# Kernel tuning notes

Hardware: AMD Instinct MI355X
Metric: run time of the kernel (lower is better)

## Reference

```python
import jax, jax.numpy as jnp
from jax import lax

D_MODEL = 1024
BATCH = 8
SEQ = 2048
DEPTH = 2

CTX_LEN = 256
GRID_W = 64
N_MOD = 9
D_FF = 2816
EPS = 1e-6
A_HEADS = 4
A_HEAD_DIM = 128
A_WIDTH = A_HEADS * A_HEAD_DIM
MLSTM_CHUNK = 128
CONV_W = 3
B_GROUPS = 4
B_GROUP_DIM = 128
B_WIDTH = B_GROUPS * B_GROUP_DIM
SGU_CHUNK = 128
EVEN_IN = 4 * A_WIDTH + 4 * A_HEADS + 2 * B_WIDTH
EVEN_MIX = A_WIDTH + B_WIDTH
C_HEADS = 16
C_KV_HEADS = 4
C_GROUP = C_HEADS // C_KV_HEADS
C_HEAD_DIM = 64
WINDOW = 128
ATTN_BLOCK = 128
ODD_QKV = (C_HEADS + 2 * C_KV_HEADS) * C_HEAD_DIM
ROPE_BASE = 10000.0
N_EVEN = (DEPTH + 1) // 2
N_ODD = DEPTH // 2


f32 = jnp.float32


def _rms_norm(t):
    tf = t.astype(f32)
    return (tf * lax.rsqrt(jnp.mean(tf * tf, axis=-1, keepdims=True) + EPS)).astype(t.dtype)


def _modulation(s, w, b):
    m = s @ w + b
    return m.reshape(s.shape[0], N_MOD, 1, D_MODEL)


def _modulate(h, shift, scale):
    return _rms_norm(h) * (1.0 + scale) + shift


def _swiglu(h, w_in, w_out):
    g, u = jnp.split(h @ w_in, 2, axis=-1)
    return (jax.nn.silu(g) * u) @ w_out


def _axial_rope_tables(T):
    rows = T // GRID_W
    row, col = jnp.meshgrid(jnp.arange(rows), jnp.arange(GRID_W), indexing='ij')
    n_freq = C_HEAD_DIM // 4
    inv = ROPE_BASE ** (-jnp.arange(n_freq, dtype=f32) / n_freq)
    ang = jnp.concatenate([row.reshape(-1, 1).astype(f32) * inv,
                           col.reshape(-1, 1).astype(f32) * inv], axis=-1)
    return jnp.cos(ang), jnp.sin(ang)


def _apply_rope(t, cos, sin):
    x1, x2 = t[..., 0::2], t[..., 1::2]
    cs = cos[None, :, None, :].astype(t.dtype)
    sn = sin[None, :, None, :].astype(t.dtype)
    return jnp.stack([x1 * cs - x2 * sn, x1 * sn + x2 * cs], axis=-1).reshape(t.shape)


def _centred_depthwise_conv(x, w):
    C = x.shape[-1]
    return lax.conv_general_dilated(x, w[:, None, :].astype(x.dtype), window_strides=(1,),
                                    padding=[(CONV_W // 2, CONV_W // 2)],
                                    dimension_numbers=('NWC', 'WIO', 'NWC'),
                                    feature_group_count=C)


def _zero_state(B_):
    return (jnp.zeros((B_, A_HEADS, A_HEAD_DIM, A_HEAD_DIM), f32),
            jnp.zeros((B_, A_HEADS, A_HEAD_DIM), f32),
            jnp.zeros((B_, A_HEADS), f32))


def _mlstm_chunkwise(q, k, v, ig, lf, state):
    B_, H, T, d = q.shape
    L = MLSTM_CHUNK
    N = T // L
    q = q.reshape(B_, H, N, L, d)
    k = k.reshape(B_, H, N, L, d)
    v = v.reshape(B_, H, N, L, d)
    ig = ig.reshape(B_, H, N, L)
    b = jnp.cumsum(lf.reshape(B_, H, N, L), axis=-1)
    g = b[..., -1]
    a = g[..., None] - b + ig
    m_loc = jnp.max(a, axis=-1)
    w = jnp.exp(a - m_loc[..., None])
    C_loc = jnp.einsum('bhnl,bhnld,bhnle->bhnde', w, k, v)
    n_loc = jnp.einsum('bhnl,bhnld->bhnd', w, k)

    def step(carry, xs):
        C, n, m = carry
        g_j, m_loc_j, C_loc_j, n_loc_j = xs
        m_new = jnp.maximum(g_j + m, m_loc_j)
        dec = jnp.exp(g_j + m - m_new)
        add = jnp.exp(m_loc_j - m_new)
        C_new = dec[..., None, None] * C + add[..., None, None] * C_loc_j
        n_new = dec[..., None] * n + add[..., None] * n_loc_j
        return (C_new, n_new, m_new), (C, n, m)

    xs = (jnp.moveaxis(g, 2, 0), jnp.moveaxis(m_loc, 2, 0),
          jnp.moveaxis(C_loc, 2, 0), jnp.moveaxis(n_loc, 2, 0))
    final, (C_prev, n_prev, m_prev) = lax.scan(step, state, xs)
    C_prev = jnp.moveaxis(C_prev, 0, 2)
    n_prev = jnp.moveaxis(n_prev, 0, 2)
    m_prev = jnp.moveaxis(m_prev, 0, 2)

    e = b + m_prev[..., None]
    tril = jnp.tril(jnp.ones((L, L), dtype=bool))
    Dm = jnp.where(tril, b[..., :, None] - b[..., None, :] + ig[..., None, :], -jnp.inf)
    m_t = jnp.maximum(e, jnp.max(Dm, axis=-1))
    S = jnp.einsum('bhntd,bhnsd->bhnts', q, k) * jnp.exp(Dm - m_t[..., None])
    inter = jnp.exp(e - m_t)
    num = (jnp.einsum('bhnts,bhnse->bhnte', S, v)
           + inter[..., None] * jnp.einsum('bhntd,bhnde->bhnte', q, C_prev))
    den = jnp.sum(S, axis=-1) + inter * jnp.einsum('bhntd,bhnd->bhnt', q, n_prev)
    h = num / jnp.maximum(jnp.abs(den), jnp.exp(-m_t))[..., None]
    return h.reshape(B_, H, T, d), final


def _flip(ts):
    return tuple(jnp.flip(t, axis=2) for t in ts)


def _even_stream_inputs(n, w_in, conv_w, gate_b):
    B_, T, _ = n.shape
    p = n @ w_in
    qk, v, o, gates, uv = jnp.split(
        p, [2 * A_WIDTH, 3 * A_WIDTH, 4 * A_WIDTH, 4 * A_WIDTH + 4 * A_HEADS], axis=-1)
    q, k = jnp.split(jax.nn.silu(_centred_depthwise_conv(qk, conv_w)), 2, axis=-1)

    def heads(t):
        return t.reshape(B_, T, A_HEADS, A_HEAD_DIM).transpose(0, 2, 1, 3).astype(f32)

    q, k, v = heads(q), heads(k) * (A_HEAD_DIM ** -0.5), heads(v)
    gt = (gates.astype(f32) + gate_b.reshape(-1).astype(f32)).reshape(B_, T, 4, A_HEADS).transpose(2, 0, 3, 1)
    fwd = (gt[0], jax.nn.log_sigmoid(gt[1]))
    bwd = (gt[2], jax.nn.log_sigmoid(gt[3]))
    return (q, k, v), fwd, bwd, o, uv


def _spatial_gating(uv, norm_g, ws, sb):
    u, v = jnp.split(jax.nn.gelu(uv), 2, axis=-1)
    v = _rms_norm(v) * norm_g
    B_, T, _ = v.shape
    vb = v.reshape(B_, T // SGU_CHUNK, SGU_CHUNK, B_GROUPS, B_GROUP_DIM)
    mixed = jnp.einsum('gpq,bnqgc->bnpgc', ws, vb) + sb.T[:, :, None]
    return u * mixed.reshape(B_, T, B_WIDTH)


def _even_output(hsum, o, uv, mnorm, sgu_g, ws, sb, w_out):
    B_, H, T, d = hsum.shape
    hn = hsum * lax.rsqrt(jnp.mean(hsum * hsum, axis=-1, keepdims=True) + EPS) * mnorm[None, :, None, :].astype(f32)
    h_a = jax.nn.sigmoid(o) * hn.transpose(0, 2, 1, 3).reshape(B_, T, A_WIDTH).astype(o.dtype)
    h_b = _spatial_gating(uv, sgu_g, ws, sb)
    return jnp.concatenate([h_a, h_b], axis=-1) @ w_out


def _even_mixer(nx, nc, w_in, w_out, conv_w, gate_b, mnorm, sgu_g, ws, sb, need_ctx):
    qkv_c, fw_c, bw_c, o_c, uv_c = _even_stream_inputs(nc, w_in, conv_w, gate_b)
    qkv_x, fw_x, bw_x, o_x, uv_x = _even_stream_inputs(nx, w_in, conv_w, gate_b)
    zero = _zero_state(nx.shape[0])
    hc_f, st_f = _mlstm_chunkwise(*qkv_c, *fw_c, zero)
    hc_b, st_b = _mlstm_chunkwise(*_flip(qkv_c), *_flip(bw_c), zero)
    hx_f, _ = _mlstm_chunkwise(*qkv_x, *fw_x, st_f)
    hx_b, _ = _mlstm_chunkwise(*_flip(qkv_x), *_flip(bw_x), st_b)
    yx = _even_output(hx_f + jnp.flip(hx_b, axis=2), o_x, uv_x, mnorm, sgu_g, ws, sb, w_out)
    yc = None
    if need_ctx:
        yc = _even_output(hc_f + jnp.flip(hc_b, axis=2), o_c, uv_c, mnorm, sgu_g, ws, sb, w_out)
    return yx, yc


def _softmax_with_sink(sink, *scores):
    ref = scores[0]
    s0 = jnp.broadcast_to(sink[None, :, :, None, None].astype(f32), ref.shape[:-1] + (1,))
    p = jax.nn.softmax(jnp.concatenate([s0] + [s.astype(f32) for s in scores], axis=-1), axis=-1)
    parts = []
    off = 1
    for s in scores:
        parts.append(p[..., off:off + s.shape[-1]])
        off += s.shape[-1]
    return parts


def _window_attention(q, k, v, kc, vc, sink):
    B_, T, _, _ = q.shape
    nb = T // ATTN_BLOCK
    scale = C_HEAD_DIM ** -0.5
    qb = (q * scale).reshape(B_, nb, ATTN_BLOCK, C_KV_HEADS, C_GROUP, C_HEAD_DIM).transpose(1, 0, 2, 3, 4, 5)
    pad = ((0, 0), (ATTN_BLOCK, ATTN_BLOCK), (0, 0), (0, 0))
    kp, vp = jnp.pad(k, pad), jnp.pad(v, pad)
    offs = jnp.arange(ATTN_BLOCK)
    band_offs = jnp.arange(3 * ATTN_BLOCK) - ATTN_BLOCK

    def block(args):
        qj, j = args
        start = j * ATTN_BLOCK
        kj = lax.dynamic_slice_in_dim(kp, start, 3 * ATTN_BLOCK, axis=1)
        vj = lax.dynamic_slice_in_dim(vp, start, 3 * ATTN_BLOCK, axis=1)
        qpos = start + offs
        kpos = start + band_offs
        valid = (jnp.abs(qpos[:, None] - kpos[None, :]) <= WINDOW) & (kpos[None, :] >= 0) & (kpos[None, :] < T)
        s_band = jnp.where(valid, jnp.einsum('bqhgd,bkhd->bhgqk', qj, kj).astype(f32), -jnp.inf)
        s_ctx = jnp.einsum('bqhgd,bkhd->bhgqk', qj, kc)
        p_ctx, p_band = _softmax_with_sink(sink, s_ctx, s_band)
        return (jnp.einsum('bhgqk,bkhd->bqhgd', p_ctx.astype(vc.dtype), vc)
                + jnp.einsum('bhgqk,bkhd->bqhgd', p_band.astype(vj.dtype), vj))

    out = lax.map(block, (qb, jnp.arange(nb)))
    return out.transpose(1, 0, 2, 3, 4, 5).reshape(B_, T, C_HEADS * C_HEAD_DIM)


def _context_attention(qc, kc, vc, sink):
    B_, Tc = qc.shape[:2]
    q = (qc * (C_HEAD_DIM ** -0.5)).reshape(B_, Tc, C_KV_HEADS, C_GROUP, C_HEAD_DIM)
    (p,) = _softmax_with_sink(sink, jnp.einsum('bqhgd,bkhd->bhgqk', q, kc))
    return jnp.einsum('bhgqk,bkhd->bqhgd', p.astype(vc.dtype), vc).reshape(B_, Tc, C_HEADS * C_HEAD_DIM)


def _odd_mixer(nx, nc, w_qkv, w_out, sink, cos, sin, need_ctx):
    B_, T, _ = nx.shape
    Tc = nc.shape[1]
    qdim = C_HEADS * C_HEAD_DIM
    kvdim = C_KV_HEADS * C_HEAD_DIM
    q, k, v = jnp.split(nx @ w_qkv, [qdim, qdim + kvdim], axis=-1)
    q = _apply_rope(q.reshape(B_, T, C_HEADS, C_HEAD_DIM), cos, sin)
    k = _apply_rope(k.reshape(B_, T, C_KV_HEADS, C_HEAD_DIM), cos, sin)
    v = v.reshape(B_, T, C_KV_HEADS, C_HEAD_DIM)
    kc, vc = jnp.split(nc @ w_qkv[:, qdim:], 2, axis=-1)
    kc = kc.reshape(B_, Tc, C_KV_HEADS, C_HEAD_DIM)
    vc = vc.reshape(B_, Tc, C_KV_HEADS, C_HEAD_DIM)
    sink = sink.reshape(C_KV_HEADS, C_GROUP)
    yx = _window_attention(q, k, v, kc, vc, sink) @ w_out
    yc = None
    if need_ctx:
        qc = (nc @ w_qkv[:, :qdim]).reshape(B_, Tc, C_HEADS, C_HEAD_DIM)
        yc = _context_attention(qc, kc, vc, sink) @ w_out
    return yx, yc


def setup_inputs(seed: int = 0) -> dict:
    key = jax.random.key(seed)
    ks = jax.random.split(key, 20)
    D = D_MODEL

    def nrm(k, shape, scale):
        return jax.random.normal(k, shape, jnp.float32) * scale
# ... rest of the reference not shown
```

## Files before the change

### kernel.hip

```cpp
#include <hip/hip_runtime.h>
#include <hip/hip_cooperative_groups.h>
#include <cstdio>
#include <cstdint>
namespace cg = cooperative_groups;
namespace pg8 {
#define PG8_LAS __attribute__((address_space(3)))
typedef unsigned short bf16_t;
typedef short bf16x8 __attribute__((ext_vector_type(8)));
typedef float f32x4 __attribute__((ext_vector_type(4)));
typedef unsigned u32x4 __attribute__((ext_vector_type(4)));
constexpr int BM = 256, BK = 64, HALF = 128, HTB = HALF * BK * 2  , STAGE_BYTES = 8 * HTB, NXCD = 8, WGM = 8;

__host__ __device__ __forceinline__ int lds_byte(int r, int c) { const int st = (r >> 4) * 2 + (c >> 5), rr = r & 15, cc = c & 31, ob = rr * 64 + cc * 2; return st * 1024 + (ob ^ (((ob >> 9) & 1) << 5)); }
__host__ __device__ __forceinline__ void stage_rc(int b, int& R, int& C) { const int st = b / 1024, sb = b % 1024, swz = sb ^ (((sb >> 9) & 1) << 5); R = (st >> 1) * 16 + swz / 64; C = (st & 1) * 32 + (swz % 64) / 2; }
__host__ __device__ __forceinline__ int perm32(int rho) { const int n = rho >> 4, i = rho & 15; return 8 * (i >> 2) + 4 * n + (i & 3); }

struct Unit { int pm, pn, k0, nt; };
struct Gemm { const bf16_t* A; const bf16_t* Bt; int M, N, K; };

struct StaticOrder {
    int nM, nN, nwg, G, c, ntf;
    __host__ __device__ void init(int M, int N, int G_, int c_, int K_) { nM = M / BM; nN = N / BM; nwg = nM * nN; G = G_; c = c_; ntf = K_ / BK; }
    __host__ __device__ __forceinline__ bool next(int i, Unit& u) const {
        const long L = (long)i * G + c; if (L >= nwg) return false;
// ... 631 lines not shown
#pragma unroll
                        for (int reg = 0; reg < 4; ++reg) { const int t = 16 * wid + 4 * q + reg;
                            const bool ok = dirc ? (s >= t) : (s <= t);
                            const float v = ok ? sacc[jb][reg] * __expf(rf[reg] + dm) : 0.f;
                            rs[reg] += v; Ss[t * LD + s] = f2bf(v); }
                    } else if (jb == zb) {
#pragma unroll
                        for (int reg = 0; reg < 4; ++reg) Ss[(16 * wid + 4 * q + reg) * LD + 16 * jb + r] = 0;
                    }
                }
#pragma unroll
                for (int reg = 0; reg < 4; ++reg) rs[reg] = row16_sum(rs[reg]);
            }
            {
                const int kh = widc >> 1;
                const f32x4 it4 = *(const LAS f32x4*)(inter + 16 * wid + 4 * q), qn4 = *(const LAS f32x4*)(qn + 16 * wid + 4 * q), en4 = *(const LAS f32x4*)(en + 16 * wid + 4 * q);
                bf16x8 qf[4];
#pragma unroll
                for (int ks = 0; ks < 4; ++ks) qf[ks] = ldsfrag(lds + OFF_Q + (16 * wid + r) * LDB + (32 * ks + 8 * q) * 2);
#pragma unroll
                for (int nt = 0; nt < 2; ++nt) {
                    f32x4 a1 = (f32x4){0.f, 0.f, 0.f, 0.f}, a2 = a1;
#pragma unroll
                    for (int ks = 0; ks < 4; ++ks) {
                        if (dirc ? (ks >= kh) : (ks <= kh)) a1 = mfma16(ldsfrag(lds + OFF_K + (16 * wid + r) * LDB + (32 * ks + 8 * q) * 2), ldsfrag(lds + OFF_VT + (16 * nt + r) * LDB + (32 * ks + 8 * q) * 2), a1);
                        a2 = mfma16(qf[ks], ldsfrag(lds + OFF_CT + (16 * nt + r) * LDB + (32 * ks + 8 * q) * 2), a2);
                    }
#pragma unroll
                    for (int reg = 0; reg < 4; ++reg) {
                        const int t = 16 * wid + 4 * q + reg;
                        const float den = rs[reg] + it4[reg] * qn4[reg];
                        const float hv = (a1[reg] + it4[reg] * a2[reg]) / fmaxf(fabsf(den), en4[reg]);
                        Hdir[((size_t)dir * MT + rbase + t) * 512 + h * 128 + es * 32 + 16 * nt + r] = f2bf(hv);
                    }
                }
            }
            asm volatile("" ::: "memory");
            if (ci + 1 < 18) MLSTM_PREFETCH(ci + 1);
            asm volatile("" ::: "memory");
            {
                bf16x8 kf[4];
#pragma unroll
                for (int ks = 0; ks < 4; ++ks) kf[ks] = ldsfrag(lds + OFF_KT + (16 * wid + r) * LDB + (32 * ks + 8 * q) * 2);
#pragma unroll
                for (int nt = 0; nt < 2; ++nt) {
                    Cacc[nt] = Cacc[nt] * dec;
#pragma unroll
                    for (int ks = 0; ks < 4; ++ks) Cacc[nt] = mfma16(kf[ks], ldsfrag(lds + OFF_VW + (16 * nt + r) * LDB + (32 * ks + 8 * q) * 2), Cacc[nt]);
                }
            }
            float nnew;
            {
                const int d = tid >> 2, part = tid & 3; float s = 0.f;
#pragma unroll
                for (int i = 0; i < 4; ++i) {
                    const u32x4 kv = *(const LAS u32x4*)(Kt + d * LD + part * 32 + i * 8);
                    const f32x4 w0 = *(const LAS f32x4*)(wl + part * 32 + i * 8), w1 = *(const LAS f32x4*)(wl + part * 32 + i * 8 + 4);
                    s += bflo(kv[0]) * w0[0] + bfhi(kv[0]) * w0[1] + bflo(kv[1]) * w0[2] + bfhi(kv[1]) * w0[3] + bflo(kv[2]) * w1[0] + bfhi(kv[2]) * w1[1] + bflo(kv[3]) * w1[2] + bfhi(kv[3]) * w1[3];
                }
                s += dppf<0xB1>(s); s += dppf<0x4E>(s);
                nnew = dec * nvec[d] + s;
            }
            __syncthreads();
#pragma unroll
            for (int nt = 0; nt < 2; ++nt) { u32x2 w; w.x = pk2(Cacc[nt][0], Cacc[nt][1]); w.y = pk2(Cacc[nt][2], Cacc[nt][3]); *(LAS u32x2*)(Ct + (16 * nt + r) * LD + 16 * wid + 4 * q) = w; }
            if ((tid & 3) == 0) nvec[tid >> 2] = nnew;
        }
        __syncthreads();
    }
}

__device__ __forceinline__ void sgu_phase(LAS unsigned char* lds, const bf16_t* P, const float* sgu_norm, const float* sgu_ws, const float* sgu_b, bf16_t* A1) {
    int tid_ = threadIdx.x; asm volatile("" : "+v"(tid_)); const int tid = tid_, lane = tid & 63, wid = __builtin_amdgcn_readfirstlane(tid >> 6), r = lane & 15, q = lane >> 4;
    constexpr int LD = 136, LDB = LD * 2, OFF_W = 0, OFF_V = 34816, OFF_R = 69632;
    LAS bf16_t* Ws = (LAS bf16_t*)(lds + OFF_W); LAS bf16_t* Vt = (LAS bf16_t*)(lds + OFF_V); LAS float* rstd = (LAS float*)(lds + OFF_R);
    for (int unit = (int)gridDim.x - 1 - (int)blockIdx.x; unit < 144; unit += gridDim.x) {
        const int n = unit % 18, b = unit / 18;
        const int rbase = n < 2 ? MX + b * CTXL + n * 128 : b * SEQ + (n - 2) * 128;
        {
            const int tok = tid >> 2, part = tid & 3; float ss = 0.f;
            const bf16_t* pv = P + (size_t)(rbase + tok) * NEV + 2560 + part * 128;
#pragma unroll 4
            for (int i = 0; i < 16; ++i) { const u32x4 w = *(const u32x4*)(pv + i * 8);
#pragma unroll
                for (int k = 0; k < 4; ++k) { const float a0 = gelu_tanh(bflo(w[k])), a1 = gelu_tanh(bfhi(w[k])); ss += a0 * a0 + a1 * a1; } }
            ss += dppf<0xB1>(ss); ss += dppf<0x4E>(ss);
            if (part == 0) rstd[tok] = 1.0f / sqrtf(ss * (1.f / 512.f) + EPS);
        }
#pragma unroll 1
        for (int g = 0; g < 4; ++g) {
#pragma unroll
            for (int it = 0; it < 4; ++it) { const int i = tid + NTHREADS * it; const int p = i >> 4, sg = i & 15;
                const float* wp = sgu_ws + ((size_t)g * 128 + p) * 128 + sg * 8; const f32x4 w0 = *(const f32x4*)wp, w1 = *(const f32x4*)(wp + 4);
                u32x4 o; o.x = pk2(w0[0], w0[1]); o.y = pk2(w0[2], w0[3]); o.z = pk2(w1[0], w1[1]); o.w = pk2(w1[2], w1[3]);
                *(LAS u32x4*)(Ws + p * LD + sg * 8) = o; }
            if (g == 0) __syncthreads();
#pragma unroll
            for (int it = 0; it < 4; ++it) { const int i = tid + NTHREADS * it; const int tq = i >> 4, sg = i & 15;
                const u32x4 w = *(const u32x4*)(P + (size_t)(rbase + tq) * NEV + 2560 + g * 128 + sg * 8);
                const float rq = rstd[tq];
                const f32x4 g0 = *(const f32x4*)(sgu_norm + g * 128 + sg * 8), g1 = *(const f32x4*)(sgu_norm + g * 128 + sg * 8 + 4);
                Vt[(sg * 8 + 0) * LD + tq] = f2bf(gelu_tanh(bflo(w[0])) * rq * g0[0]); Vt[(sg * 8 + 1) * LD + tq] = f2bf(gelu_tanh(bfhi(w[0])) * rq * g0[1]);
                Vt[(sg * 8 + 2) * LD + tq] = f2bf(gelu_tanh(bflo(w[1])) * rq * g0[2]); Vt[(sg * 8 + 3) * LD + tq] = f2bf(gelu_tanh(bfhi(w[1])) * rq * g0[3]);
                Vt[(sg * 8 + 4) * LD + tq] = f2bf(gelu_tanh(bflo(w[2])) * rq * g1[0]); Vt[(sg * 8 + 5) * LD + tq] = f2bf(gelu_tanh(bfhi(w[2])) * rq * g1[1]);
                Vt[(sg * 8 + 6) * LD + tq] = f2bf(gelu_tanh(bflo(w[3])) * rq * g1[2]); Vt[(sg * 8 + 7) * LD + tq] = f2bf(gelu_tanh(bfhi(w[3])) * rq * g1[3]); }
            __syncthreads();
            {
                bf16x8 wf[4];
#pragma unroll
                for (int ks = 0; ks < 4; ++ks) wf[ks] = ldsfrag(lds + OFF_W + (16 * wid + r) * LDB + (32 * ks + 8 * q) * 2);
                const float sbp = sgu_b[g * 128 + 16 * wid + r];
                const size_t R = (size_t)(rbase + 16 * wid + r);
#pragma unroll
                for (int jb = 0; jb < 8; ++jb) {
                    f32x4 acc = (f32x4){0.f, 0.f, 0.f, 0.f};
#pragma unroll
                    for (int ks = 0; ks < 4; ++ks) acc = mfma16(ldsfrag(lds + OFF_V + (16 * jb + r) * LDB + (32 * ks + 8 * q) * 2), wf[ks], acc);
                    const u32x2 uu = *(const u32x2*)(P + R * NEV + 2048 + g * 128 + 16 * jb + 4 * q);
                    u32x2 w; w.x = pk2(gelu_tanh(bflo(uu.x)) * (acc[0] + sbp), gelu_tanh(bfhi(uu.x)) * (acc[1] + sbp)); w.y = pk2(gelu_tanh(bflo(uu.y)) * (acc[2] + sbp), gelu_tanh(bfhi(uu.y)) * (acc[3] + sbp));
                    *(u32x2*)(A1 + R * D + 512 + g * 128 + 16 * jb + 4 * q) = w;
                }
            }
            __syncthreads();
        }
    }
}

__device__ __forceinline__ void combine_phase(const bf16_t* Hdir, const bf16_t* P, const float* mnorm, bf16_t* A1) {
    int tid_ = threadIdx.x; asm volatile("" : "+v"(tid_)); const int tid = tid_, lane = tid & 63, wid = __builtin_amdgcn_readfirstlane(tid >> 6);
    for (int R = blockIdx.x * 8 + wid; R < MT; R += gridDim.x * 8) {
        const int col = lane * 8;
        const u32x4 h0 = *(const u32x4*)(Hdir + (size_t)R * 512 + col), h1 = *(const u32x4*)(Hdir + ((size_t)MT + R) * 512 + col);
        float a[8];
#pragma unroll
        for (int k = 0; k < 4; ++k) { a[2 * k] = bflo(h0[k]) + bflo(h1[k]); a[2 * k + 1] = bfhi(h0[k]) + bfhi(h1[k]); }
        float ss = 0.f;
#pragma unroll
        for (int k = 0; k < 8; ++k) ss += a[k] * a[k];
        ss = row16_sum(ss);
        const float rstd = 1.0f / sqrtf(ss * (1.f / 128.f) + EPS);
        const f32x4 m0 = *(const f32x4*)(mnorm + col), m1 = *(const f32x4*)(mnorm + col + 4);
        const u32x4 ov = *(const u32x4*)(P + (size_t)R * NEV + 1536 + col);
        u32x4 w;
        w.x = pk2(sigmoid_f(bflo(ov[0])) * a[0] * rstd * m0[0], sigmoid_f(bfhi(ov[0])) * a[1] * rstd * m0[1]);
        w.y = pk2(sigmoid_f(bflo(ov[1])) * a[2] * rstd * m0[2], sigmoid_f(bfhi(ov[1])) * a[3] * rstd * m0[3]);
        w.z = pk2(sigmoid_f(bflo(ov[2])) * a[4] * rstd * m1[0], sigmoid_f(bfhi(ov[2])) * a[5] * rstd * m1[1]);
        w.w = pk2(sigmoid_f(bflo(ov[3])) * a[6] * rstd * m1[2], sigmoid_f(bfhi(ov[3])) * a[7] * rstd * m1[3]);
        *(u32x4*)(A1 + (size_t)R * D + col) = w;
    }
}

__device__ __forceinline__ void attn_phase(LAS unsigned char* lds, const bf16_t* QKV, const float* sink, bf16_t* A1) {
    int tid_ = threadIdx.x; asm volatile("" : "+v"(tid_)); const int tid = tid_, lane = tid & 63, wid = __builtin_amdgcn_readfirstlane(tid >> 6), r = lane & 15, q = lane >> 4;
    constexpr int LK = 72, LKB = LK * 2, OFF_K = 0, OFF_V = 9216, OFF_P = 18432, PSZ = 64 * LKB;
    LAS bf16_t* Ks = (LAS bf16_t*)(lds + OFF_K); LAS bf16_t* Vt = (LAS bf16_t*)(lds + OFF_V);
    LAS bf16_t* Ps = (LAS bf16_t*)(lds + OFF_P + wid * PSZ);
    const LAS unsigned char* Pb = lds + OFF_P + wid * PSZ;
    for (int unit = blockIdx.x; unit < 512; unit += gridDim.x) {
        asm volatile("" : "+s"(QKV), "+s"(A1));
        const int hk = unit & 3, j = (unit >> 2) & 15, b = unit >> 6;
        const int g = wid >> 1, hq = hk * 4 + g, tok0 = (wid & 1) * 64;
        const int qrow0 = b * SEQ + j * 128 + tok0;
        bf16x8 qf[4][2];
#pragma unroll
        for (int mt = 0; mt < 4; ++mt)
#pragma unroll
            for (int ks = 0; ks < 2; ++ks) qf[mt][ks] = *(const bf16x8*)(QKV + (size_t)(qrow0 + 16 * mt + r) * NQKV + hq * 64 + 32 * ks + 8 * q);
        float mrun[4], lrun[4]; f32x4 oacc[4][4];
        const float sk = sink[hq];
#pragma unroll
        for (int mt = 0; mt < 4; ++mt) { mrun[mt] = sk; lrun[mt] = 1.f;
#pragma unroll
            for (int dt = 0; dt < 4; ++dt) oacc[dt][mt] = (f32x4){0.f, 0.f, 0.f, 0.f}; }
        const int tfirst = 0, tlast = (j == 15) ? 7 : 9;
        u32x4 kvn, vvn;
        const unsigned voffk = (unsigned)(((tid >> 3) * NQKV + (tid & 7) * 8) * 2);
#define ATTN_TILE_ROW(ti_) ((ti_) < 4 ? MX + b * CTXL + (ti_) * 64 : b * SEQ + (j - 1 + (((ti_) - 4) >> 1)) * 128 + (((ti_) - 4) & 1) * 64)
#define ATTN_LOAD(ti_) do { const char* kp_ = (const char*)(QKV + (size_t)ATTN_TILE_ROW(ti_) * NQKV + 1024 + hk * 64); kvn = *(const u32x4*)(kp_ + voffk); vvn = *(const u32x4*)(kp_ + 512 + voffk); } while (0)
        ATTN_LOAD(tfirst);
        for (int ti = tfirst; ti <= tlast; ++ti) {
            if (j == 0 && (ti == 4 || ti == 5)) continue;
            int kpos0; bool band;
            if (ti < 4) { kpos0 = 0; band = false; }
            else { const int kb = j - 1 + ((ti - 4) >> 1); kpos0 = kb * 128 + ((ti - 4) & 1) * 64; band = (kb != j); }
            __syncthreads();
            {
                const int key = tid >> 3, sg = tid & 7;
                *(LAS u32x4*)(Ks + key * LK + sg * 8) = kvn;
#pragma unroll
                for (int w2 = 0; w2 < 4; ++w2) { Vt[(sg * 8 + 2 * w2) * LK + key] = (bf16_t)(vvn[w2] & 0xffffu); Vt[(sg * 8 + 2 * w2 + 1) * LK + key] = (bf16_t)(vvn[w2] >> 16); }
            }
            { int tn = ti + 1; if (j == 0 && tn == 4) tn = 6; if (tn <= tlast) ATTN_LOAD(tn); }
            __syncthreads();
            {
#pragma unroll
                for (int mt = 0; mt < 4; ++mt) {
                    f32x4 s[4];
#pragma unroll
                    for (int nt = 0; nt < 4; ++nt) { f32x4 a = (f32x4){0.f, 0.f, 0.f, 0.f}; a = mfma16(ldsfrag(lds + OFF_K + (16 * nt + r) * LKB + (8 * q) * 2), qf[mt][0], a); a = mfma16(ldsfrag(lds + OFF_K + (16 * nt + r) * LKB + (32 + 8 * q) * 2), qf[mt][1], a); s[nt] = a; }
                    if (band) {
                        const int qp = j * 128 + tok0 + 16 * mt + r;
#pragma unroll
                        for (int nt = 0; nt < 4; ++nt)
#pragma unroll
                            for (int i = 0; i < 4; ++i) { const int df = qp - (kpos0 + 16 * nt + 4 * q + i); if (df > 128 || df < -128) s[nt][i] = -1e30f; }
                    }
                    float mx = fmaxf(fmaxf(fmaxf(s[0][0], s[0][1]), fmaxf(s[0][2], s[0][3])), fmaxf(fmaxf(s[1][0], s[1][1]), fmaxf(s[1][2], s[1][3])));
                    mx = fmaxf(mx, fmaxf(fmaxf(fmaxf(s[2][0], s[2][1]), fmaxf(s[2][2], s[2][3])), fmaxf(fmaxf(s[3][0], s[3][1]), fmaxf(s[3][2], s[3][3]))));
                    mx = fmaxf(mx, __shfl_xor(mx, 16)); mx = fmaxf(mx, __shfl_xor(mx, 32));
                    const float mn = fmaxf(mrun[mt], mx), alpha = __expf(mrun[mt] - mn);
                    float rsum = 0.f;
#pragma unroll
                    for (int nt = 0; nt < 4; ++nt) {
                        const float p0 = __expf(s[nt][0] - mn), p1 = __expf(s[nt][1] - mn), p2 = __expf(s[nt][2] - mn), p3 = __expf(s[nt][3] - mn);
                        rsum += (p0 + p1) + (p2 + p3);
                        u32x2 w; w.x = pk2(p0, p1); w.y = pk2(p2, p3);
                        *(LAS u32x2*)(Ps + (16 * mt + r) * LK + 16 * nt + 4 * q) = w;
                    }
                    rsum += __shfl_xor(rsum, 16); rsum += __shfl_xor(rsum, 32);
                    lrun[mt] = lrun[mt] * alpha + rsum; mrun[mt] = mn;
#pragma unroll
                    for (int dt = 0; dt < 4; ++dt) oacc[dt][mt] *= alpha;
                    asm volatile("" ::: "memory");
                }
            }
#pragma unroll
            for (int mt = 0; mt < 4; ++mt) {
                const bf16x8 p0 = ldsfrag(Pb + (16 * mt + r) * LKB + (8 * q) * 2), p1 = ldsfrag(Pb + (16 * mt + r) * LKB + (32 + 8 * q) * 2);
#pragma unroll
                for (int dt = 0; dt < 4; ++dt) {
                    oacc[dt][mt] = mfma16(ldsfrag(lds + OFF_V + (16 * dt + r) * LKB + (8 * q) * 2), p0, oacc[dt][mt]);
                    oacc[dt][mt] = mfma16(ldsfrag(lds + OFF_V + (16 * dt + r) * LKB + (32 + 8 * q) * 2), p1, oacc[dt][mt]);
                }
                asm volatile("" ::: "memory");
            }
        }
#pragma unroll
        for (int mt = 0; mt < 4; ++mt) { const float inv = 1.f / lrun[mt]; const size_t R = (size_t)(qrow0 + 16 * mt + r);
#pragma unroll
            for (int dt = 0; dt < 4; ++dt) { const f32x4 o = oacc[dt][mt] * inv; u32x2 w; w.x = pk2(o[0], o[1]); w.y = pk2(o[2], o[3]);
                *(u32x2*)(A1 + R * D + hq * 64 + 16 * dt + 4 * q) = w; } }
    }
    __syncthreads();
}

__device__ __forceinline__ void final_phase(float* out, const float* fnorm) {
    int tid_ = threadIdx.x; asm volatile("" : "+v"(tid_)); const int tid = tid_, lane = tid & 63, wid = __builtin_amdgcn_readfirstlane(tid >> 6);
    for (int R = blockIdx.x * 8 + wid; R < MX; R += gridDim.x * 8) {
        float* src = out + (size_t)R * D;
        f32x4 v[4]; float ss = 0.f;
#pragma unroll
        for (int j = 0; j < 4; ++j) { v[j] = *(const f32x4*)(src + 256 * j + 4 * lane); ss += (v[j][0] * v[j][0] + v[j][1] * v[j][1]) + (v[j][2] * v[j][2] + v[j][3] * v[j][3]); }
        const float rstd = 1.0f / sqrtf(wave_sum(ss) * (1.f / D) + EPS);
#pragma unroll
        for (int j = 0; j < 4; ++j) { const f32x4 w = *(const f32x4*)(fnorm + 256 * j + 4 * lane); *(f32x4*)(src + 256 * j + 4 * lane) = v[j] * rstd * w; }
    }
}

#define GAS __attribute__((address_space(1)))
typedef GAS unsigned gu32;
#define RLX_AGENT __ATOMIC_RELAXED, __HIP_MEMORY_SCOPE_AGENT
#define XB_TMO      128
#define XB_XCNT(j)  (256  + 64 * (j))
#define XB_XSUB(j)  (1280 + 64 * (j))
#define XB_XGEN(j)  (2304 + 64 * (j))
#define XB_TOP      3328
#define XB_TOPGEN   3392
#define XCD_BAR_WORDS 3456
#define XB_SPIN_CAP (1u << 18)

__device__ __forceinline__ unsigned xb_ld(unsigned* p)              { return __hip_atomic_load(p, __ATOMIC_RELAXED, __HIP_MEMORY_SCOPE_AGENT); }
__device__ __forceinline__ unsigned xb_add(unsigned* p, unsigned v) { return __hip_atomic_fetch_add(p, v, __ATOMIC_RELAXED, __HIP_MEMORY_SCOPE_AGENT); }
__device__ __forceinline__ unsigned xb_xcc_id() { return (unsigned)__builtin_amdgcn_s_getreg((3 << 11) | 20) & 0xFu; }
#define XB_SPIN(cond, bar) do { unsigned _sp = 0; while (cond) { __builtin_amdgcn_s_sleep(1); \
    if ((++_sp & 255u) == 0u) { if (xb_ld(&(bar)[XB_TMO])) break; if (_sp > XB_SPIN_CAP) { atomicAdd(&(bar)[XB_TMO], 1u); break; } } } } while (0)

struct XcdBarrier {
    unsigned* bar; unsigned x;
    volatile LAS unsigned* st;
};

__device__ __forceinline__ XcdBarrier xcd_barrier_post(unsigned* bar, volatile LAS unsigned* st) {
    XcdBarrier b; b.bar = bar; b.x = xb_xcc_id(); b.st = st;
    if (threadIdx.x == 0) (void)xb_add(&bar[XB_XCNT(b.x)], 1u);
    return b;
}
__device__ __forceinline__ void xcd_barrier_complete(unsigned* bar, unsigned x, unsigned& nloc, unsigned& nx) {
    const unsigned G = gridDim.x * gridDim.y * gridDim.z;
    unsigned sum, cnt, mine, sp = 0u;
    for (;;) {
        sum = 0u; cnt = 0u;
#pragma unroll 1
        for (unsigned j = 0; j < 16; ++j) { const unsigned c = xb_ld(&bar[XB_XCNT(j)]); sum += c; cnt += (c > 0u) ? 1u : 0u; }
        mine = xb_ld(&bar[XB_XCNT(x)]);
        if (sum == G) break;
        __builtin_amdgcn_s_sleep(1);
        if ((++sp & 255u) == 0u) { if (xb_ld(&bar[XB_TMO])) break; if (sp > XB_SPIN_CAP) { atomicAdd(&bar[XB_TMO], 1u); break; } }
    }
    nloc = mine > 0u ? mine : 1u; nx = cnt > 0u ? cnt : 1u;
}

__device__ __forceinline__ void xcd_barrier(const XcdBarrier& b) {
    asm volatile("s_waitcnt vmcnt(0)" ::: "memory");
    __syncthreads();
    if (threadIdx.x == 0) {
        unsigned* bar = b.bar;
        __builtin_amdgcn_s_waitcnt(0);
        unsigned nloc = b.st[0], nx = b.st[1];
        if (nloc == 0u) { xcd_barrier_complete(bar, b.x, nloc, nx); b.st[0] = nloc; b.st[1] = nx; }
        const unsigned old = xb_add(&bar[XB_XSUB(b.x)], 1u);
        const unsigned gen = old / nloc;
        if (old + 1u == (gen + 1u) * nloc) {
            __builtin_amdgcn_fence(__ATOMIC_RELEASE, "agent");
            asm volatile("s_waitcnt vmcnt(0)" ::: "memory");
            const unsigned og = xb_add(&bar[XB_TOP], 1u);
            const unsigned tg = og / nx;
            if (og + 1u == (tg + 1u) * nx) xb_add(&bar[XB_TOPGEN], 1u);
            else XB_SPIN(xb_ld(&bar[XB_TOPGEN]) == tg, bar);
            __builtin_amdgcn_fence(__ATOMIC_ACQUIRE, "agent");
            xb_add(&bar[XB_XGEN(b.x)], 1u);
            asm volatile("s_waitcnt vmcnt(0)" ::: "memory");
        } else {
            XB_SPIN(xb_ld(&bar[XB_XGEN(b.x)]) == gen, bar);
            __builtin_amdgcn_fence(__ATOMIC_ACQUIRE, "agent");
            asm volatile("s_waitcnt vmcnt(0)" ::: "memory");
        }
    }
    __syncthreads();
}

#ifndef MK_SINGLE
#define MK_SINGLE 1
#endif
constexpr int NPHASES = 24;
#ifndef EN_PREP
#define EN_PREP 1
#endif
#ifndef REP_MASK
#define REP_MASK 0
#endif
#ifndef USE_CG_FIRST
#define USE_CG_FIRST 0
#endif
#ifndef NSYNC_REP
#define NSYNC_REP 1
#endif
#ifndef EN_ALL
#define EN_ALL 1
#endif
#ifndef EN_P0
#define EN_P0 EN_ALL
#endif
#ifndef EN_NORM
#define EN_NORM EN_ALL
#endif
#ifndef EN_GEMM
#define EN_GEMM (EN_ALL ? 15 : 0)
#endif
#ifndef EN_MLSTM
#define EN_MLSTM EN_ALL
#endif
#ifndef EN_SGU
#define EN_SGU EN_ALL
#endif
#ifndef EN_COMB
#define EN_COMB EN_ALL
#endif
#ifndef EN_ATTN
#define EN_ATTN EN_ALL
#endif
#ifndef EN_FINAL
#define EN_FINAL EN_ALL
#endif
__global__ void __launch_bounds__(NTHREADS, 2) fwd_kernel(Args a_unused) {
    extern __shared__ __attribute__((aligned(16))) unsigned char lds_raw[];
    LAS unsigned char* lds = (LAS unsigned char*)lds_raw;
    cg::grid_group grid = cg::this_grid();
    unsigned char* ws = KA(ws);
    const int G = gridDim.x, c = blockIdx.x;
    float* Hx = KA(out); float* Hc = (float*)(ws + WS_HC);
    bf16_t* A0 = (bf16_t*)(ws + WS_A0); bf16_t* A1 = (bf16_t*)(ws + WS_A1); bf16_t* BIG = (bf16_t*)(ws + WS_BIG);
    bf16_t* Hdir = (bf16_t*)(ws + WS_A0);
    const float* mod = (const float*)(ws + WS_MOD);
    float* gates = (float*)(ws + WS_GATES);
    const int lo = KA(ph_lo), hi = KA(ph_hi);
    volatile LAS unsigned* barst = (volatile LAS unsigned*)(lds + LDS_BYTES - 16);
    if (threadIdx.x < 2) barst[threadIdx.x] = 0u;
    __syncthreads();
// ... 103 lines not shown
```

Measured before the change: 2.251 ms.

## Double-buffer K/V tiles and keep softmax probabilities in registers in attention

The attention phase now uses two LDS K/V buffers. The next tile is stored while the current one is computed, which cuts the loop to one barrier per tile instead of two. The P matrix is no longer written to and reread from LDS; the MFMA output layout is repacked directly into the B-operand fragment, with V fragments read in a matching permuted order. This removes LDS round trips and a barrier per tile, at the cost of more LDS footprint and more registers for the V fragments.

```diff
diff --git a/kernel.hip b/kernel.hip
--- a/kernel.hip
+++ b/kernel.hip
@@ -807,10 +807,7 @@
 
 __device__ __forceinline__ void attn_phase(LAS unsigned char* lds, const bf16_t* QKV, const float* sink, bf16_t* A1) {
     int tid_ = threadIdx.x; asm volatile("" : "+v"(tid_)); const int tid = tid_, lane = tid & 63, wid = __builtin_amdgcn_readfirstlane(tid >> 6), r = lane & 15, q = lane >> 4;
-    constexpr int LK = 72, LKB = LK * 2, OFF_K = 0, OFF_V = 9216, OFF_P = 18432, PSZ = 64 * LKB;
-    LAS bf16_t* Ks = (LAS bf16_t*)(lds + OFF_K); LAS bf16_t* Vt = (LAS bf16_t*)(lds + OFF_V);
-    LAS bf16_t* Ps = (LAS bf16_t*)(lds + OFF_P + wid * PSZ);
-    const LAS unsigned char* Pb = lds + OFF_P + wid * PSZ;
+    constexpr int LK = 72, LKB = LK * 2, BUFB = 18432, OFF_V = 9216;
     for (int unit = blockIdx.x; unit < 512; unit += gridDim.x) {
         asm volatile("" : "+s"(QKV), "+s"(A1));
         const int hk = unit & 3, j = (unit >> 2) & 15, b = unit >> 6;
@@ -827,68 +824,73 @@
         for (int mt = 0; mt < 4; ++mt) { mrun[mt] = sk; lrun[mt] = 1.f;
 #pragma unroll
             for (int dt = 0; dt < 4; ++dt) oacc[dt][mt] = (f32x4){0.f, 0.f, 0.f, 0.f}; }
-        const int tfirst = 0, tlast = (j == 15) ? 7 : 9;
+        const int tlast = (j == 15) ? 7 : 9;
         u32x4 kvn, vvn;
         const unsigned voffk = (unsigned)(((tid >> 3) * NQKV + (tid & 7) * 8) * 2);
 #define ATTN_TILE_ROW(ti_) ((ti_) < 4 ? MX + b * CTXL + (ti_) * 64 : b * SEQ + (j - 1 + (((ti_) - 4) >> 1)) * 128 + (((ti_) - 4) & 1) * 64)
+#define ATTN_NEXT(ti_) ((j == 0 && (ti_) == 3) ? 6 : (ti_) + 1)
 #define ATTN_LOAD(ti_) do { const char* kp_ = (const char*)(QKV + (size_t)ATTN_TILE_ROW(ti_) * NQKV + 1024 + hk * 64); kvn = *(const u32x4*)(kp_ + voffk); vvn = *(const u32x4*)(kp_ + 512 + voffk); } while (0)
-        ATTN_LOAD(tfirst);
-        for (int ti = tfirst; ti <= tlast; ++ti) {
-            if (j == 0 && (ti == 4 || ti == 5)) continue;
+#define ATTN_STORE(buf_) do { const int key_ = tid >> 3, sg_ = tid & 7; LAS bf16_t* Kd_ = (LAS bf16_t*)(lds + (buf_) * BUFB); LAS bf16_t* Vd_ = (LAS bf16_t*)(lds + (buf_) * BUFB + OFF_V); \
+            *(LAS u32x4*)(Kd_ + key_ * LK + sg_ * 8) = kvn; \
+            _Pragma("unroll") for (int w2 = 0; w2 < 4; ++w2) { Vd_[(sg_ * 8 + 2 * w2) * LK + key_] = (bf16_t)(vvn[w2] & 0xffffu); Vd_[(sg_ * 8 + 2 * w2 + 1) * LK + key_] = (bf16_t)(vvn[w2] >> 16); } } while (0)
+        ATTN_LOAD(0);
+        __syncthreads();
+        ATTN_STORE(0);
+        ATTN_LOAD(1);
+        int ti = 0, idx = 0;
+        for (;;) {
+            __syncthreads();
+            const int buf = idx & 1, tnext = ATTN_NEXT(ti);
+            if (tnext <= tlast) { ATTN_STORE(buf ^ 1); const int t2 = ATTN_NEXT(tnext); if (t2 <= tlast) ATTN_LOAD(t2); }
             int kpos0; bool band;
             if (ti < 4) { kpos0 = 0; band = false; }
             else { const int kb = j - 1 + ((ti - 4) >> 1); kpos0 = kb * 128 + ((ti - 4) & 1) * 64; band = (kb != j); }
-            __syncthreads();
-            {
-                const int key = tid >> 3, sg = tid & 7;
-                *(LAS u32x4*)(Ks + key * LK + sg * 8) = kvn;
-#pragma unroll
-                for (int w2 = 0; w2 < 4; ++w2) { Vt[(sg * 8 + 2 * w2) * LK + key] = (bf16_t)(vvn[w2] & 0xffffu); Vt[(sg * 8 + 2 * w2 + 1) * LK + key] = (bf16_t)(vvn[w2] >> 16); }
-            }
-            { int tn = ti + 1; if (j == 0 && tn == 4) tn = 6; if (tn <= tlast) ATTN_LOAD(tn); }
-            __syncthreads();
-            {
-#pragma unroll
-                for (int mt = 0; mt < 4; ++mt) {
-                    f32x4 s[4];
-#pragma unroll
-                    for (int nt = 0; nt < 4; ++nt) { f32x4 a = (f32x4){0.f, 0.f, 0.f, 0.f}; a = mfma16(ldsfrag(lds + OFF_K + (16 * nt + r) * LKB + (8 * q) * 2), qf[mt][0], a); a = mfma16(ldsfrag(lds + OFF_K + (16 * nt + r) * LKB + (32 + 8 * q) * 2), qf[mt][1], a); s[nt] = a; }
-                    if (band) {
-                        const int qp = j * 128 + tok0 + 16 * mt + r;
-#pragma unroll
-                        for (int nt = 0; nt < 4; ++nt)
-#pragma unroll
-                            for (int i = 0; i < 4; ++i) { const int df = qp - (kpos0 + 16 * nt + 4 * q + i); if (df > 128 || df < -128) s[nt][i] = -1e30f; }
-                    }
-                    float mx = fmaxf(fmaxf(fmaxf(s[0][0], s[0][1]), fmaxf(s[0][2], s[0][3])), fmaxf(fmaxf(s[1][0], s[1][1]), fmaxf(s[1][2], s[1][3])));
-                    mx = fmaxf(mx, fmaxf(fmaxf(fmaxf(s[2][0], s[2][1]), fmaxf(s[2][2], s[2][3])), fmaxf(fmaxf(s[3][0], s[3][1]), fmaxf(s[3][2], s[3][3]))));
-                    mx = fmaxf(mx, __shfl_xor(mx, 16)); mx = fmaxf(mx, __shfl_xor(mx, 32));
-                    const float mn = fmaxf(mrun[mt], mx), alpha = __expf(mrun[mt] - mn);
-                    float rsum = 0.f;
-#pragma unroll
-                    for (int nt = 0; nt < 4; ++nt) {
-                        const float p0 = __expf(s[nt][0] - mn), p1 = __expf(s[nt][1] - mn), p2 = __expf(s[nt][2] - mn), p3 = __expf(s[nt][3] - mn);
-                        rsum += (p0 + p1) + (p2 + p3);
-                        u32x2 w; w.x = pk2(p0, p1); w.y = pk2(p2, p3);
-                        *(LAS u32x2*)(Ps + (16 * mt + r) * LK + 16 * nt + 4 * q) = w;
-                    }
-                    rsum += __shfl_xor(rsum, 16); rsum += __shfl_xor(rsum, 32);
-                    lrun[mt] = lrun[mt] * alpha + rsum; mrun[mt] = mn;
-#pragma unroll
-                    for (int dt = 0; dt < 4; ++dt) oacc[dt][mt] *= alpha;
-                    asm volatile("" ::: "memory");
-                }
-            }
+            const LAS unsigned char* Kb = lds + buf * BUFB; const LAS unsigned char* Vb = lds + buf * BUFB + OFF_V;
+            bf16x8 vf[4][2];
+#pragma unroll
+            for (int dt = 0; dt < 4; ++dt)
+#pragma unroll
+                for (int a2 = 0; a2 < 2; ++a2) {
+                    const u32x2 lo = *(const LAS u32x2*)(Vb + (16 * dt + r) * LKB + (32 * a2 + 4 * q) * 2), hi = *(const LAS u32x2*)(Vb + (16 * dt + r) * LKB + (32 * a2 + 16 + 4 * q) * 2);
+                    u32x4 t4; t4.x = lo.x; t4.y = lo.y; t4.z = hi.x; t4.w = hi.y; vf[dt][a2] = __builtin_bit_cast(bf16x8, t4);
+                }
 #pragma unroll
             for (int mt = 0; mt < 4; ++mt) {
-                const bf16x8 p0 = ldsfrag(Pb + (16 * mt + r) * LKB + (8 * q) * 2), p1 = ldsfrag(Pb + (16 * mt + r) * LKB + (32 + 8 * q) * 2);
-#pragma unroll
-                for (int dt = 0; dt < 4; ++dt) {
-                    oacc[dt][mt] = mfma16(ldsfrag(lds + OFF_V + (16 * dt + r) * LKB + (8 * q) * 2), p0, oacc[dt][mt]);
-                    oacc[dt][mt] = mfma16(ldsfrag(lds + OFF_V + (16 * dt + r) * LKB + (32 + 8 * q) * 2), p1, oacc[dt][mt]);
+                f32x4 s[4];
+#pragma unroll
+                for (int nt = 0; nt < 4; ++nt) { f32x4 a = (f32x4){0.f, 0.f, 0.f, 0.f};
+                    a = mfma16(ldsfrag(Kb + (16 * nt + r) * LKB + (8 * q) * 2), qf[mt][0], a); a = mfma16(ldsfrag(Kb + (16 * nt + r) * LKB + (32 + 8 * q) * 2), qf[mt][1], a); s[nt] = a; }
+                if (band) {
+                    const int qp = j * 128 + tok0 + 16 * mt + r;
+#pragma unroll
+                    for (int nt = 0; nt < 4; ++nt)
+#pragma unroll
+                        for (int i = 0; i < 4; ++i) { const int df = qp - (kpos0 + 16 * nt + 4 * q + i); if (df > 128 || df < -128) s[nt][i] = -1e30f; }
+                }
+                float mx = fmaxf(fmaxf(fmaxf(s[0][0], s[0][1]), fmaxf(s[0][2], s[0][3])), fmaxf(fmaxf(s[1][0], s[1][1]), fmaxf(s[1][2], s[1][3])));
+                mx = fmaxf(mx, fmaxf(fmaxf(fmaxf(s[2][0], s[2][1]), fmaxf(s[2][2], s[2][3])), fmaxf(fmaxf(s[3][0], s[3][1]), fmaxf(s[3][2], s[3][3]))));
+                mx = fmaxf(mx, __shfl_xor(mx, 16)); mx = fmaxf(mx, __shfl_xor(mx, 32));
+                const float mn = fmaxf(mrun[mt], mx), alpha = __expf(mrun[mt] - mn);
+                float rsum = 0.f; u32x2 pw[4];
+#pragma unroll
+                for (int nt = 0; nt < 4; ++nt) {
+                    const float p0 = __expf(s[nt][0] - mn), p1 = __expf(s[nt][1] - mn), p2 = __expf(s[nt][2] - mn), p3 = __expf(s[nt][3] - mn);
+                    rsum += (p0 + p1) + (p2 + p3);
+                    pw[nt].x = pk2(p0, p1); pw[nt].y = pk2(p2, p3);
+                }
+                rsum += __shfl_xor(rsum, 16); rsum += __shfl_xor(rsum, 32);
+                lrun[mt] = lrun[mt] * alpha + rsum; mrun[mt] = mn;
+#pragma unroll
+                for (int a2 = 0; a2 < 2; ++a2) {
+                    u32x4 t4; t4.x = pw[2 * a2].x; t4.y = pw[2 * a2].y; t4.z = pw[2 * a2 + 1].x; t4.w = pw[2 * a2 + 1].y;
+                    const bf16x8 pb = __builtin_bit_cast(bf16x8, t4);
+#pragma unroll
+                    for (int dt = 0; dt < 4; ++dt) { if (a2 == 0) oacc[dt][mt] *= alpha; oacc[dt][mt] = mfma16(vf[dt][a2], pb, oacc[dt][mt]); }
                 }
                 asm volatile("" ::: "memory");
             }
+            if (tnext > tlast) break;
+            ti = tnext; ++idx;
         }
 #pragma unroll
         for (int mt = 0; mt < 4; ++mt) { const float inv = 1.f / lrun[mt]; const size_t R = (size_t)(qrow0 + 16 * mt + r);
```

After: 2.232 ms. About the same (-0.9%).
